# Performance work log

Hardware: AMD Instinct MI355X
Metric: run time of the kernel (lower is better)

Reference implementation:

```python
"""One inference step (1 trunk layer) of a hybrid chunk-causal streaming encoder.

Layer (sandwich norm, parallel gated branches):
  xn  = RMSNorm(x)
  z   = xn @ W_in  -> [lru_x | lru_gate | gmlp_u | gmlp_v | merge_gates]   (one combined input projection)
  A: Hawk RG-LRU branch: width-4 causal depthwise conv -> RG-LRU scan -> * gelu(lru_gate) -> W_br_a
  B: gMLP spatial gating: gelu(u) * (Ws_masked @ LN(gelu(v)) + b_s) over 128-position chunks, 8 channel groups -> W_br_b
  mix = (sigmoid(g_a) * o_a + sigmoid(g_b) * o_b) @ W_out      (one output projection)
  x  += RMSNorm(mix);  x += RMSNorm(SwiGLU(RMSNorm(x)))

Inputs:
  x_prompt          (BATCH, SEQ, D_MODEL)            first SEQ frames of new streams
  x_sample          (DEC_BATCH, DEC_SEQ, D_MODEL)    next frames of running streams (positions PAST_LEN..)
  state_rglru_h     (DEPTH, DEC_BATCH, D_RNN)        RG-LRU hidden state after PAST_LEN frames
  state_rglru_conv  (DEPTH, DEC_BATCH, CONV_W-1, D_RNN) last 3 conv input rows
  weights (leading DEPTH axis).
Outputs (tuple):
  y_prompt          (BATCH, SEQ, D_MODEL)
  y_sample          (DEC_BATCH, DEC_SEQ, D_MODEL)
  new_h_prompt      (DEPTH, BATCH, D_RNN)
  new_conv_prompt   (DEPTH, BATCH, CONV_W-1, D_RNN)
  new_h_sample      (DEPTH, DEC_BATCH, D_RNN)
  new_conv_sample   (DEPTH, DEC_BATCH, CONV_W-1, D_RNN)
  new_v_sample      (DEPTH, DEC_BATCH, DEC_SEQ, D_GMLP)  normalised gMLP v rows of the new partial chunk
"""
import jax, jax.numpy as jnp
from jax import lax

D_MODEL = 1024
BATCH = 16
SEQ = 2048
DEPTH = 1
DEC_BATCH = 16
DEC_SEQ = 32

CHUNK = 64
D_RNN = 1024
N_RNN_HEADS = 16
RNN_HEAD_DIM = D_RNN // N_RNN_HEADS
CONV_W = 4
LRU_C = 8.0
D_GMLP = 1024
N_GMLP_GROUPS = 8
GMLP_GROUP_DIM = D_GMLP // N_GMLP_GROUPS
MLP_CHUNK = 128
D_FF = ((8 * D_MODEL // 3 + 255) // 256) * 256
D_IN = 2 * D_RNN + 2 * D_GMLP + 2 * D_MODEL
EPS = 1e-6


def rmsnorm(x, g):
    xf = x.astype(jnp.float32)
    y = xf * lax.rsqrt(jnp.mean(xf * xf, axis=-1, keepdims=True) + EPS) * g.astype(jnp.float32)
    return y.astype(x.dtype)


def layernorm(x, g, b):
    xf = x.astype(jnp.float32)
    mu = jnp.mean(xf, axis=-1, keepdims=True)
    var = jnp.mean(jnp.square(xf - mu), axis=-1, keepdims=True)
    y = (xf - mu) * lax.rsqrt(var + EPS) * g.astype(jnp.float32) + b.astype(jnp.float32)
    return y.astype(x.dtype)


def causal_conv(x, prev, w, b):
    T = x.shape[1]
    xp = jnp.concatenate([prev.astype(x.dtype), x], axis=1)
    y = b + sum(xp[:, k:k + T] * w[k] for k in range(CONV_W))
    return y, xp[:, -(CONV_W - 1):]


def _lin_combine(left, right):
    a1, b1 = left
    a2, b2 = right
    return a1 * a2, a2 * b1 + b2


def rglru(x, h0, w_a, b_a, w_x, b_x, lam):
    B, T, _ = x.shape
    xh = x.reshape(B, T, N_RNN_HEADS, RNN_HEAD_DIM)
    r = jax.nn.sigmoid(jnp.einsum('bthi,hij->bthj', xh, w_a) + b_a).reshape(B, T, D_RNN)
    i = jax.nn.sigmoid(jnp.einsum('bthi,hij->bthj', xh, w_x) + b_x).reshape(B, T, D_RNN)
    log_a = -LRU_C * r.astype(jnp.float32) * jax.nn.softplus(-lam.astype(jnp.float32))
    a = jnp.exp(log_a)
    mult = jnp.sqrt(-jnp.expm1(2.0 * log_a))
    u = mult * (i * x).astype(jnp.float32)
    u = u.at[:, 0].add(a[:, 0] * h0.astype(jnp.float32))
    _, h = lax.associative_scan(_lin_combine, (a, u), axis=1)
    return h.astype(x.dtype), h[:, -1].astype(x.dtype)


def spatial_gate(v, w_s, b_s):
    B, T, _ = v.shape
    L = min(T, MLP_CHUNK)
    N = T // L
    vh = v.reshape(B, N, L, N_GMLP_GROUPS, GMLP_GROUP_DIM)
    pos = jnp.arange(L)
    mask = (pos[None, :] // CHUNK) <= (pos[:, None] // CHUNK)
    w = jnp.where(mask[None], w_s[:, :L, :L], jnp.zeros((), w_s.dtype))
    out = jnp.einsum('gpq,bnqgd->bnpgd', w, vh) + b_s[:, :L].T[None, None, :, :, None]
    return out.reshape(B, T, D_GMLP)


def layer(x, h0, conv_prev, g_pre_mix, w_in, conv_w, conv_b, w_a, b_a, w_x, b_x, lam,
          w_br_a, ln_g, ln_b, w_s, b_s, w_br_b, w_out, g_post_mix,
          g_pre_ffn, w_ffn_in, w_ffn_out, g_post_ffn):
    xn = rmsnorm(x, g_pre_mix)
    z = xn @ w_in
    xa, ga, u, v, gates = jnp.split(
        z, [D_RNN, 2 * D_RNN, 2 * D_RNN + D_GMLP, 2 * D_RNN + 2 * D_GMLP], axis=-1)
    xc, conv_new = causal_conv(xa, conv_prev, conv_w, conv_b)
    hseq, h_last = rglru(xc, h0, w_a, b_a, w_x, b_x, lam)
    o_a = (hseq * jax.nn.gelu(ga)) @ w_br_a
    vn = layernorm(jax.nn.gelu(v), ln_g, ln_b)
    o_b = (jax.nn.gelu(u) * spatial_gate(vn, w_s, b_s)) @ w_br_b
    g_a, g_b = jnp.split(jax.nn.sigmoid(gates), 2, axis=-1)
    mix = (g_a * o_a + g_b * o_b) @ w_out
    x = x + rmsnorm(mix, g_post_mix)
    hn = rmsnorm(x, g_pre_ffn)
    gate, up = jnp.split(hn @ w_ffn_in, 2, axis=-1)
    f = (jax.nn.silu(gate) * up) @ w_ffn_out
    x = x + rmsnorm(f, g_post_ffn)
    return x, h_last, conv_new, vn


def setup_inputs(seed: int = 0) -> dict:
    key = jax.random.key(seed)
    ks = jax.random.split(key, 32)
    f32 = jnp.float32

    def nrm(k, shape, scale):
        return jax.random.normal(k, shape, f32) * scale

    def gain(k, shape):
        return 1.0 + 0.05 * jax.random.normal(k, shape, f32)

    a0 = jax.random.uniform(ks[11], (DEPTH, D_RNN), f32, 0.9, 0.999)
    sp = -jnp.log(a0) / LRU_C
    lam = -jnp.log(jnp.expm1(sp))
    return {
        "x_prompt": nrm(ks[0], (BATCH, SEQ, D_MODEL), 1.0),
        "x_sample": nrm(ks[1], (DEC_BATCH, DEC_SEQ, D_MODEL), 1.0),
        "state_rglru_h": nrm(ks[2], (DEPTH, DEC_BATCH, D_RNN), 0.5),
        "state_rglru_conv": nrm(ks[3], (DEPTH, DEC_BATCH, CONV_W - 1, D_RNN), 1.0),
        "g_pre_mix": gain(ks[4], (DEPTH, D_MODEL)),
        "w_in": nrm(ks[5], (DEPTH, D_MODEL, D_IN), D_MODEL ** -0.5),
        "conv_w": nrm(ks[6], (DEPTH, CONV_W, D_RNN), CONV_W ** -0.5),
        "conv_b": nrm(ks[7], (DEPTH, D_RNN), 0.01),
        "w_a": nrm(ks[8], (DEPTH, N_RNN_HEADS, RNN_HEAD_DIM, RNN_HEAD_DIM), RNN_HEAD_DIM ** -0.5),
        "b_a": nrm(ks[9], (DEPTH, N_RNN_HEADS, RNN_HEAD_DIM), 0.01),
        "w_x": nrm(ks[10], (DEPTH, N_RNN_HEADS, RNN_HEAD_DIM, RNN_HEAD_DIM), RNN_HEAD_DIM ** -0.5),
        "b_x": nrm(ks[12], (DEPTH, N_RNN_HEADS, RNN_HEAD_DIM), 0.01),
        "lam": lam,
        "w_br_a": nrm(ks[13], (DEPTH, D_RNN, D_MODEL), D_RNN ** -0.5),
        "ln_g": gain(ks[14], (DEPTH, D_GMLP)),
        "ln_b": nrm(ks[15], (DEPTH, D_GMLP), 0.01),
        "w_s": nrm(ks[16], (DEPTH, N_GMLP_GROUPS, MLP_CHUNK, MLP_CHUNK), MLP_CHUNK ** -0.5),
        "b_s": gain(ks[17], (DEPTH, N_GMLP_GROUPS, MLP_CHUNK)),
        "w_br_b": nrm(ks[18], (DEPTH, D_GMLP, D_MODEL), D_GMLP ** -0.5),
        "w_out": nrm(ks[19], (DEPTH, D_MODEL, D_MODEL), D_MODEL ** -0.5),
        "g_post_mix": gain(ks[20], (DEPTH, D_MODEL)),
        "g_pre_ffn": gain(ks[21], (DEPTH, D_MODEL)),
        "w_ffn_in": nrm(ks[22], (DEPTH, D_MODEL, 2 * D_FF), D_MODEL ** -0.5),
        "w_ffn_out": nrm(ks[23], (DEPTH, D_FF, D_MODEL), D_FF ** -0.5),
        "g_post_ffn": gain(ks[24], (DEPTH, D_MODEL)),
    }


def reference(x_prompt, x_sample, state_rglru_h, state_rglru_conv,
              g_pre_mix, w_in, conv_w, conv_b, w_a, b_a, w_x, b_x, lam,
              w_br_a, ln_g, ln_b, w_s, b_s, w_br_b, w_out, g_post_mix,
              g_pre_ffn, w_ffn_in, w_ffn_out, g_post_ffn):
    xp = x_prompt
    xs = x_sample
    bp = x_prompt.shape[0]
    hp_list, cp_list, hs_list, cs_list, vs_list = [], [], [], [], []
    for l in range(DEPTH):
        params = (g_pre_mix[l], w_in[l], conv_w[l], conv_b[l], w_a[l], b_a[l], w_x[l], b_x[l], lam[l],
                  w_br_a[l], ln_g[l], ln_b[l], w_s[l], b_s[l], w_br_b[l], w_out[l], g_post_mix[l],
                  g_pre_ffn[l], w_ffn_in[l], w_ffn_out[l], g_post_ffn[l])
        h0_p = jnp.zeros((bp, D_RNN), xp.dtype)
        c0_p = jnp.zeros((bp, CONV_W - 1, D_RNN), xp.dtype)
        xp, hp, cp, _ = layer(xp, h0_p, c0_p, *params)
        xs, hs, cs, vs = layer(xs, state_rglru_h[l], state_rglru_conv[l], *params)
        hp_list.append(hp)
        cp_list.append(cp)
        hs_list.append(hs)
        cs_list.append(cs)
        vs_list.append(vs)
    new_h_prompt = jnp.stack(hp_list)
    new_conv_prompt = jnp.stack(cp_list)
    new_h_sample = jnp.stack(hs_list)
    new_conv_sample = jnp.stack(cs_list)
    new_v_sample = jnp.stack(vs_list)
    return (xp, xs, new_h_prompt, new_conv_prompt, new_h_sample, new_conv_sample, new_v_sample)
```

## Files before the change

kernel.hip:

```cpp
#include <hip/hip_runtime.h>
#include <cstdio>
#include <cstdint>

#ifndef MK_N_LAUNCHES
#define MK_N_LAUNCHES 1
#endif

namespace pg8 {
#define PG8_LAS __attribute__((address_space(3)))
typedef unsigned short bf16_t;
typedef short bf16x8 __attribute__((ext_vector_type(8)));
typedef float f32x4 __attribute__((ext_vector_type(4)));
typedef unsigned u32x4 __attribute__((ext_vector_type(4)));
constexpr int BM = 256, BK = 64, HALF = 128, HTB = HALF * BK * 2  , STAGE_BYTES = 8 * HTB, NXCD = 8, WGM = 8;

__host__ __device__ __forceinline__ int lds_byte(int r, int c) { const int st = (r >> 4) * 2 + (c >> 5), rr = r & 15, cc = c & 31, ob = rr * 64 + cc * 2; return st * 1024 + (ob ^ (((ob >> 9) & 1) << 5)); }
__host__ __device__ __forceinline__ void stage_rc(int b, int& R, int& C) { const int st = b / 1024, sb = b % 1024, swz = sb ^ (((sb >> 9) & 1) << 5); R = (st >> 1) * 16 + swz / 64; C = (st & 1) * 32 + (swz % 64) / 2; }
__host__ __device__ __forceinline__ int perm32(int rho) { const int n = rho >> 4, i = rho & 15; return 8 * (i >> 2) + 4 * n + (i & 3); }

struct Unit { int pm, pn; };
struct Gemm { const bf16_t* A; const bf16_t* Bt; int lda, ldb, K; };

struct StaticOrder {
    int nM, nN, nwg, G, c;
    __host__ __device__ void init(int M, int N, int G_, int c_) { nM = M / BM; nN = N / BM; nwg = nM * nN; G = G_; c = c_; }
    __host__ __device__ bool next(int i, Unit& u) const {
        const long L = (long)i * G + c; if (L >= nwg) return false;
        int wgid = (int)L; { const int q = nwg / NXCD, r = nwg % NXCD, xcd = wgid % NXCD, off = wgid / NXCD; wgid = (xcd < r ? xcd * (q + 1) : r * (q + 1) + (xcd - r) * q) + off; }
        const int nig = WGM * nN, gid = wgid / nig, fm = gid * WGM, gsz = (nM - fm) < WGM ? (nM - fm) : WGM;
        u.pm = fm + ((wgid % nig) % gsz); u.pn = (wgid % nig) / gsz; return true;
    }
    __device__ __forceinline__ void a_ready(const Unit&) const {}
    __device__ __forceinline__ void done(const Unit&) const {}
};

__device__ __forceinline__ unsigned cvt_pk_bf16(float lo, float hi) { unsigned r; asm volatile("v_cvt_pk_bf16_f32 %0, %1, %2" : "=v"(r) : "v"(lo), "v"(hi)); return r; }
__device__ __forceinline__ float bf_lo(unsigned w) { return __uint_as_float(w << 16); }
__device__ __forceinline__ float bf_hi(unsigned w) { return __uint_as_float(w & 0xffff0000u); }
__device__ __forceinline__ float sigmoid_f(float x) { return __builtin_amdgcn_rcpf(1.0f + __builtin_amdgcn_exp2f(-1.4426950408889634f * x)); }
__device__ __forceinline__ float gelu_tanh_f(float x) { const float t = x * (-2.3022081986f + -0.1029432446f * x * x); return x * __builtin_amdgcn_rcpf(1.0f + __builtin_amdgcn_exp2f(t)); }
__device__ __forceinline__ float silu_f(float x) { return x * sigmoid_f(x); }

struct EpiZ {
    static constexpr bool PERM = true, AFTER_DRAIN = false, HAS_MID = false; static constexpr int TMID = -1;
    bf16_t* Z; int ldc;
    __device__ __forceinline__ void mid(f32x4 (&)[2][2][4][2], const Unit&, int, int, int, int) const {}
    __device__ __forceinline__ void operator()(const f32x4 (&acc)[2][2][4][2], const Unit& u, int wr, int wc, int fr, int fq) const {
        int row0 = u.pm * BM + wr * 64 + fr; const int col0 = u.pn * BM + wc * 32 + 8 * fq; asm volatile("" : "+v"(row0));
        const int mode = u.pn < 4 ? 0 : (u.pn < 16 ? 1 : 2);
#pragma unroll
        for (int ai = 0; ai < 2; ++ai)
#pragma unroll
            for (int m = 0; m < 4; ++m) { bf16_t* rowp = Z + (size_t)(row0 + ai * HALF + m * 16) * ldc + col0;
#pragma unroll
                for (int bj = 0; bj < 2; ++bj) { f32x4 v0 = acc[ai][bj][m][0], v1 = acc[ai][bj][m][1];
                    if (mode == 1) {
#pragma unroll
                        for (int j = 0; j < 4; ++j) { v0[j] = gelu_tanh_f(v0[j]); v1[j] = gelu_tanh_f(v1[j]); } }
                    else if (mode == 2) {
#pragma unroll
                        for (int j = 0; j < 4; ++j) { v0[j] = sigmoid_f(v0[j]); v1[j] = sigmoid_f(v1[j]); } }
                    u32x4 w; w.x = cvt_pk_bf16(v0[0], v0[1]); w.y = cvt_pk_bf16(v0[2], v0[3]); w.z = cvt_pk_bf16(v1[0], v1[1]); w.w = cvt_pk_bf16(v1[2], v1[3]);
                    *(u32x4*)(rowp + bj * HALF) = w; } }
    }
};
struct EpiBf16 {
    static constexpr bool PERM = true, AFTER_DRAIN = false, HAS_MID = false; static constexpr int TMID = -1;
    bf16_t* O; int ldc;
    __device__ __forceinline__ void mid(f32x4 (&)[2][2][4][2], const Unit&, int, int, int, int) const {}
    __device__ __forceinline__ void operator()(const f32x4 (&acc)[2][2][4][2], const Unit& u, int wr, int wc, int fr, int fq) const {
        int row0 = u.pm * BM + wr * 64 + fr; const int col0 = u.pn * BM + wc * 32 + 8 * fq; asm volatile("" : "+v"(row0));
#pragma unroll
        for (int ai = 0; ai < 2; ++ai)
#pragma unroll
            for (int m = 0; m < 4; ++m) { bf16_t* rowp = O + (size_t)(row0 + ai * HALF + m * 16) * ldc + col0;
#pragma unroll
                for (int bj = 0; bj < 2; ++bj) { const f32x4 v0 = acc[ai][bj][m][0], v1 = acc[ai][bj][m][1];
                    u32x4 w; w.x = cvt_pk_bf16(v0[0], v0[1]); w.y = cvt_pk_bf16(v0[2], v0[3]); w.z = cvt_pk_bf16(v1[0], v1[1]); w.w = cvt_pk_bf16(v1[2], v1[3]);
                    *(u32x4*)(rowp + bj * HALF) = w; } }
    }
};
struct EpiGate {
    static constexpr bool PERM = true, AFTER_DRAIN = false, HAS_MID = true; static constexpr int TMID = 16;
    const bf16_t* Zg; int ldz;
    bf16_t* O; int ldc;
    __device__ __forceinline__ void mid(f32x4 (&acc)[2][2][4][2], const Unit& u, int wr, int wc, int fr, int fq) const {
        int row0 = u.pm * BM + wr * 64 + fr; const int col0 = u.pn * BM + wc * 32 + 8 * fq; asm volatile("" : "+v"(row0));
#pragma unroll
        for (int ai = 0; ai < 2; ++ai)
#pragma unroll
            for (int m = 0; m < 4; ++m) { const bf16_t* rowp = Zg + (size_t)(row0 + ai * HALF + m * 16) * ldz + col0;
#pragma unroll
                for (int bj = 0; bj < 2; ++bj) { const u32x4 ga = *(const u32x4*)(rowp + bj * HALF), gb = *(const u32x4*)(rowp + 1024 + bj * HALF);
                    f32x4 r0, r1;
                    r0[0] = bf_lo(ga.x) * __builtin_amdgcn_rcpf(fmaxf(bf_lo(gb.x), 1e-30f)); r0[1] = bf_hi(ga.x) * __builtin_amdgcn_rcpf(fmaxf(bf_hi(gb.x), 1e-30f));
                    r0[2] = bf_lo(ga.y) * __builtin_amdgcn_rcpf(fmaxf(bf_lo(gb.y), 1e-30f)); r0[3] = bf_hi(ga.y) * __builtin_amdgcn_rcpf(fmaxf(bf_hi(gb.y), 1e-30f));
                    r1[0] = bf_lo(ga.z) * __builtin_amdgcn_rcpf(fmaxf(bf_lo(gb.z), 1e-30f)); r1[1] = bf_hi(ga.z) * __builtin_amdgcn_rcpf(fmaxf(bf_hi(gb.z), 1e-30f));
                    r1[2] = bf_lo(ga.w) * __builtin_amdgcn_rcpf(fmaxf(bf_lo(gb.w), 1e-30f)); r1[3] = bf_hi(ga.w) * __builtin_amdgcn_rcpf(fmaxf(bf_hi(gb.w), 1e-30f));
                    acc[ai][bj][m][0] *= r0; acc[ai][bj][m][1] *= r1; } }
    }
    __device__ __forceinline__ void operator()(const f32x4 (&acc)[2][2][4][2], const Unit& u, int wr, int wc, int fr, int fq) const {
        int row0 = u.pm * BM + wr * 64 + fr; const int col0 = u.pn * BM + wc * 32 + 8 * fq; asm volatile("" : "+v"(row0));
#pragma unroll
        for (int ai = 0; ai < 2; ++ai)
#pragma unroll
            for (int m = 0; m < 4; ++m) { const size_t r = (size_t)(row0 + ai * HALF + m * 16);
#pragma unroll
                for (int bj = 0; bj < 2; ++bj) { const u32x4 gb = *(const u32x4*)(Zg + r * ldz + col0 + 1024 + bj * HALF);
                    f32x4 v0 = acc[ai][bj][m][0], v1 = acc[ai][bj][m][1];
                    v0[0] *= fmaxf(bf_lo(gb.x), 1e-30f); v0[1] *= fmaxf(bf_hi(gb.x), 1e-30f); v0[2] *= fmaxf(bf_lo(gb.y), 1e-30f); v0[3] *= fmaxf(bf_hi(gb.y), 1e-30f);
                    v1[0] *= fmaxf(bf_lo(gb.z), 1e-30f); v1[1] *= fmaxf(bf_hi(gb.z), 1e-30f); v1[2] *= fmaxf(bf_lo(gb.w), 1e-30f); v1[3] *= fmaxf(bf_hi(gb.w), 1e-30f);
                    u32x4 w; w.x = cvt_pk_bf16(v0[0], v0[1]); w.y = cvt_pk_bf16(v0[2], v0[3]); w.z = cvt_pk_bf16(v1[0], v1[1]); w.w = cvt_pk_bf16(v1[2], v1[3]);
                    *(u32x4*)(O + r * ldc + col0 + bj * HALF) = w; } }
    }
};
struct EpiSwiGLU {
    static constexpr bool PERM = true, AFTER_DRAIN = false, HAS_MID = false; static constexpr int TMID = -1;
    bf16_t* O; int ldc;
    __device__ __forceinline__ void mid(f32x4 (&)[2][2][4][2], const Unit&, int, int, int, int) const {}
    __device__ __forceinline__ void operator()(const f32x4 (&acc)[2][2][4][2], const Unit& u, int wr, int wc, int fr, int fq) const {
        int row0 = u.pm * BM + wr * 64 + fr; const int col0 = u.pn * HALF + wc * 32 + 8 * fq; asm volatile("" : "+v"(row0));
#pragma unroll
        for (int ai = 0; ai < 2; ++ai)
#pragma unroll
            for (int m = 0; m < 4; ++m) { bf16_t* rowp = O + (size_t)(row0 + ai * HALF + m * 16) * ldc + col0;
                f32x4 v0, v1;
#pragma unroll
                for (int j = 0; j < 4; ++j) { v0[j] = silu_f(acc[ai][0][m][0][j]) * acc[ai][1][m][0][j]; v1[j] = silu_f(acc[ai][0][m][1][j]) * acc[ai][1][m][1][j]; }
                u32x4 w; w.x = cvt_pk_bf16(v0[0], v0[1]); w.y = cvt_pk_bf16(v0[2], v0[3]); w.z = cvt_pk_bf16(v1[0], v1[1]); w.w = cvt_pk_bf16(v1[2], v1[3]);
                *(u32x4*)rowp = w; }
    }
};

template <class Epi, class Sched, bool ALIGN_EPI = false, bool SP2 = false>
__device__ __forceinline__ void gemm_phase(PG8_LAS unsigned char* lds, const Gemm g, const Sched& S, const Epi& E) {
    const int tid = threadIdx.x, wid = __builtin_amdgcn_readfirstlane(tid >> 6), lane = tid & 63, wr = wid >> 2, wc = wid & 3, fr = lane & 15, fq = lane >> 4;
    const int K = g.K, nt = K / BK;
    unsigned voffA[2], voffB[2];
#pragma unroll
    for (int i = 0; i < 2; ++i) { int R, C; stage_rc(tid * 16 + i * 8192, R, C); const int Rb = Epi::PERM ? ((R & ~31) + perm32(R & 31)) : R;
        voffA[i] = (unsigned)(R * g.lda + C) * 2u; voffB[i] = (unsigned)(Rb * g.ldb + C) * 2u; }
    const size_t kstep = (size_t)(BK * 2);
    const size_t hstepA = (size_t)HALF * g.lda * 2, hstepB = (size_t)HALF * g.ldb * 2;
    const size_t tstepA = 2 * hstepA, tstepB = 2 * hstepB;
    const unsigned ldsw = (unsigned)wid * 1024u;
    const int aoff = lds_byte(wr * 64 + fr, fq * 8), boff = lds_byte(wc * 32 + fr, fq * 8);
#define PG8_SA(b, h) (((b) * 2 + (h)) * HTB)
#define PG8_SB(b, h) ((4 + (b) * 2 + (h)) * HTB)
#define PG8_STAGE(bufoff, gbase, voff) do { _Pragma("unroll") for (int _i = 0; _i < 2; ++_i) \
        __builtin_amdgcn_global_load_lds((const unsigned*)((const char*)(gbase) + (voff)[_i]), (PG8_LAS unsigned*)(lds + (bufoff) + ldsw + _i * 8192), 16, 0, 0); } while (0)
#define PG8_LDA(dst, b, h) do { _Pragma("unroll") for (int m = 0; m < 4; ++m) _Pragma("unroll") for (int k = 0; k < 2; ++k) dst[m][k] = *(const PG8_LAS bf16x8*)(lds + PG8_SA(b, h) + aoff + m * 2048 + k * 1024); } while (0)
#define PG8_LDB(dst, b, h) do { _Pragma("unroll") for (int n = 0; n < 2; ++n) _Pragma("unroll") for (int k = 0; k < 2; ++k) dst[n][k] = *(const PG8_LAS bf16x8*)(lds + PG8_SB(b, h) + boff + n * 2048 + k * 1024); } while (0)
#define PG8_MMA(ai, bj, At, Bt) do { __builtin_amdgcn_s_setprio(1); _Pragma("unroll") for (int m = 0; m < 4; ++m) _Pragma("unroll") for (int n = 0; n < 2; ++n) _Pragma("unroll") for (int k = 0; k < 2; ++k) \
        acc[ai][bj][m][n] = __builtin_amdgcn_mfma_f32_16x16x32_bf16(Bt[n][k], At[m][k], acc[ai][bj][m][n], 0, 0, 0); __builtin_amdgcn_s_setprio(0); } while (0)
#define PG8_WAIT_V(n) asm volatile("s_waitcnt vmcnt(" #n ")" ::: "memory")
#define PG8_WAIT_L(n) asm volatile("s_waitcnt lgkmcnt(" #n ")" ::: "memory")
#define PG8_BAR __builtin_amdgcn_s_barrier()
#define PG8_SCHED __builtin_amdgcn_sched_barrier(0)
// ... 328 lines not shown
            for (int rr = 0; rr < 2; ++rr) { const int tl = 2 * tr + rr, t = t0 + tl; float xc[8];
#pragma unroll
                for (int e = 0; e < 8; ++e) xc[e] = cbv[e] + cw[0][e] * f[rr][e] + cw[1][e] * f[rr + 1][e] + cw[2][e] * f[rr + 2][e] + cw[3][e] * f[rr + 3][e];
                *(LAS f32x4*)(XC + tl * 64 + cg * 8) = (f32x4){xc[0], xc[1], xc[2], xc[3]}; *(LAS f32x4*)(XC + tl * 64 + cg * 8 + 4) = (f32x4){xc[4], xc[5], xc[6], xc[7]};
                v4u pw; pw.x = pk2(xc[0], xc[1]); pw.y = pk2(xc[2], xc[3]); pw.z = pk2(xc[4], xc[5]); pw.w = pk2(xc[6], xc[7]);
                *(LAS v4u*)(XCB + tl * 72 + cg * 8) = pw;
                if (t >= T - 3 && t < T) { float* oc = out_conv + (size_t)(t - (T - 3)) * DM + ch0;
                    *(GAS f32x4*)oc = (f32x4){f[rr + 3][0], f[rr + 3][1], f[rr + 3][2], f[rr + 3][3]}; *(GAS f32x4*)(oc + 4) = (f32x4){f[rr + 3][4], f[rr + 3][5], f[rr + 3][6], f[rr + 3][7]}; }
            }
        }
        __syncthreads();
        if (tb * 32 < nrows) {
            f32x16 accr, acci;
#pragma unroll
            for (int i = 0; i < 16; ++i) { accr[i] = 0.f; acci[i] = 0.f; }
#pragma unroll
            for (int ks = 0; ks < 4; ++ks) { const bf16x8 A = *(const LAS bf16x8*)(XCB + (tb * 32 + (lane & 31)) * 72 + ks * 16 + hi * 8);
                accr = __builtin_amdgcn_mfma_f32_32x32x16_bf16(A, Br[ks], accr, 0, 0, 0);
                acci = __builtin_amdgcn_mfma_f32_32x32x16_bf16(A, Bi[ks], acci, 0, 0, 0); }
#pragma unroll
            for (int rg = 0; rg < 16; ++rg) { const int tl = tb * 32 + (rg & 3) + 8 * (rg >> 2) + 4 * hi;
                const float xcv = XC[tl * 64 + jl];
                const float r = pg8::sigmoid_f(accr[rg] + ba), ig = pg8::sigmoid_f(acci[rg] + bx);
                const float l2a = cA * r;
                const float av = __builtin_amdgcn_exp2f(l2a);
                const float y = l2a * 1.3862943611198906f;
                const float ser = -y * (1.0f + y * (0.5f + y * (0.16666667f + y * (0.041666668f + y * (0.0083333338f + y * 0.0013888889f)))));
                const float om = (y > -0.25f) ? ser : (1.0f - av * av);
                const float uv = sqrtf(om) * (ig * xcv);
                AS[tl * 64 + jl] = av; US[tl * 64 + jl] = uv; }
        }
        __syncthreads();
        if (seg * 16 < nrows) { float Ap = 1.f, Bp = 0.f;
#pragma unroll
            for (int s = 0; s < 16; ++s) { const float av = AS[(seg * 16 + s) * 64 + sc], uv = US[(seg * 16 + s) * 64 + sc]; Bp = av * Bp + uv; Ap *= av; }
            SEGA[seg * 64 + sc] = Ap; SEGB[seg * 64 + sc] = Bp; }
        __syncthreads();
        if (seg * 16 < nrows) { float h = CAR[par * 64 + sc];
            for (int sg = 0; sg < seg; ++sg) h = SEGA[sg * 64 + sc] * h + SEGB[sg * 64 + sc];
#pragma unroll
            for (int s = 0; s < 16; ++s) { const int tl = seg * 16 + s; h = AS[tl * 64 + sc] * h + US[tl * 64 + sc]; US[tl * 64 + sc] = h;
                if (t0 + tl == T - 1) out_h[hd * 64 + sc] = h; }
            if (seg == 7) CAR[(par ^ 1) * 64 + sc] = h; }
        __syncthreads();
#pragma unroll
        for (int rr = 0; rr < 2; ++rr) { const int tl = 2 * tr + rr;
            if (tl < nrows) { bf16* zp = Z + (size_t)(row0 + t0 + tl) * DIN + 1024 + ch0; const v4u w = *(const GAS v4u*)zp;
                const f32x4 h0v = *(const LAS f32x4*)(US + tl * 64 + cg * 8), h1v = *(const LAS f32x4*)(US + tl * 64 + cg * 8 + 4);
                v4u o; o.x = pk2(h0v.x * bflo(w.x), h0v.y * bfhi(w.x)); o.y = pk2(h0v.z * bflo(w.y), h0v.w * bfhi(w.y));
                o.z = pk2(h1v.x * bflo(w.z), h1v.y * bfhi(w.z)); o.w = pk2(h1v.z * bflo(w.w), h1v.w * bfhi(w.w));
                *(GAS v4u*)zp = o; } }
    }
}

__device__ __forceinline__ int vt_off(int d, int q) { return d * 256 + ((((q >> 3) ^ (d & 15) ^ ((d >> 4) & 7)) & 15) << 4) + (q & 7) * 2; }
__device__ __forceinline__ void p2b_item(Frame& F, const Args& a, int item) {
    LAS unsigned char* lds = F.lds;
    LAS unsigned char* VT = lds;
    LAS float* ST = (LAS float*)(lds + 32768);
    bf16* Z = (bf16*)(a.ws + WS_Z);
    const int tid = F.tid, lane = F.lane, wave = F.wave;
    const bool sample = item >= MP / 128;
    const int row0 = item * 128;
    const bf16* Wm = (const bf16*)(a.ws + (sample ? WS_WSS : WS_WSM));
    __syncthreads();
    for (int rr = 0; rr < 16; ++rr) { const int q = wave * 16 + rr; const bf16* zp = Z + (size_t)(row0 + q) * DIN + 3072;
        const v4u w0 = *(const GAS v4u*)(zp + lane * 8), w1 = *(const GAS v4u*)(zp + 512 + lane * 8);
        float v[16]; v[0] = bflo(w0.x); v[1] = bfhi(w0.x); v[2] = bflo(w0.y); v[3] = bfhi(w0.y); v[4] = bflo(w0.z); v[5] = bfhi(w0.z); v[6] = bflo(w0.w); v[7] = bfhi(w0.w);
        v[8] = bflo(w1.x); v[9] = bfhi(w1.x); v[10] = bflo(w1.y); v[11] = bfhi(w1.y); v[12] = bflo(w1.z); v[13] = bfhi(w1.z); v[14] = bflo(w1.w); v[15] = bfhi(w1.w);
        float s = 0.f;
#pragma unroll
        for (int e = 0; e < 16; ++e) s += v[e];
        const float mean = wave_sum(s) * (1.f / 1024.f); float s2 = 0.f;
#pragma unroll
        for (int e = 0; e < 16; ++e) { const float d = v[e] - mean; s2 += d * d; }
        const float rstd = 1.0f / sqrtf(wave_sum(s2) * (1.f / 1024.f) + EPS);
        if (lane == 0) { ST[q * 2] = mean; ST[q * 2 + 1] = rstd; } }
    __syncthreads();
    const int cchunk = tid & 15, qg = tid >> 4;
    const int db = wave & 3, pb0 = (wave >> 2) * 2, hi = lane >> 5;
    for (int g = 0; g < 8; ++g) {
        { const int d0 = cchunk * 8, col = g * 128 + d0;
          const f32x4 g0 = *(const GAS f32x4*)(a.in[I_LNG] + col), g1 = *(const GAS f32x4*)(a.in[I_LNG] + col + 4), b0 = *(const GAS f32x4*)(a.in[I_LNB] + col), b1 = *(const GAS f32x4*)(a.in[I_LNB] + col + 4);
          const float lg[8] = {g0.x, g0.y, g0.z, g0.w, g1.x, g1.y, g1.z, g1.w}, lb[8] = {b0.x, b0.y, b0.z, b0.w, b1.x, b1.y, b1.z, b1.w};
          float vn[4][8];
#pragma unroll
          for (int r = 0; r < 4; ++r) { const int q = qg * 4 + r; const v4u w = *(const GAS v4u*)(Z + (size_t)(row0 + q) * DIN + 3072 + col);
              const float mean = ST[q * 2], rstd = ST[q * 2 + 1];
              const float x[8] = {bflo(w.x), bfhi(w.x), bflo(w.y), bfhi(w.y), bflo(w.z), bfhi(w.z), bflo(w.w), bfhi(w.w)};
#pragma unroll
              for (int e = 0; e < 8; ++e) vn[r][e] = (x[e] - mean) * rstd * lg[e] + lb[e];
              if (sample) { float* ov = a.out + O_VS + (size_t)(row0 - MP + q) * DM + col;
                  *(GAS f32x4*)ov = (f32x4){vn[r][0], vn[r][1], vn[r][2], vn[r][3]}; *(GAS f32x4*)(ov + 4) = (f32x4){vn[r][4], vn[r][5], vn[r][6], vn[r][7]}; } }
#pragma unroll
          for (int e = 0; e < 8; ++e) { v2u o; o.x = pk2(vn[0][e], vn[1][e]); o.y = pk2(vn[2][e], vn[3][e]); *(LAS v2u*)(VT + vt_off(d0 + e, qg * 4)) = o; } }
        __syncthreads();
        { f32x16 acc[2];
#pragma unroll
          for (int i = 0; i < 16; ++i) { acc[0][i] = 0.f; acc[1][i] = 0.f; }
          const bf16* wg = Wm + (size_t)g * 16384;
          const int kmax = (!sample && pb0 == 0) ? 4 : 8;
          const int d = db * 32 + (lane & 31);
          for (int ks = 0; ks < kmax; ++ks) { const bf16x8 A = *(const LAS bf16x8*)(VT + vt_off(d, ks * 16 + hi * 8));
#pragma unroll
              for (int pi = 0; pi < 2; ++pi) { const bf16x8 B = *(const GAS bf16x8*)(wg + ((pb0 + pi) * 32 + (lane & 31)) * 128 + ks * 16 + hi * 8);
                  acc[pi] = __builtin_amdgcn_mfma_f32_32x32x16_bf16(A, B, acc[pi], 0, 0, 0); } }
#pragma unroll
          for (int pi = 0; pi < 2; ++pi) { const int p = (pb0 + pi) * 32 + (lane & 31); const float bs = a.in[I_BS][g * 128 + (sample ? (p & 31) : p)];
              bf16* zrow = Z + (size_t)(row0 + p) * DIN + 2048 + g * 128 + db * 32 + 4 * hi;
#pragma unroll
              for (int rq = 0; rq < 4; ++rq) { bf16* zp = zrow + 8 * rq; const v2u w = *(const GAS v2u*)zp;
                  v2u o; o.x = pk2((acc[pi][rq * 4 + 0] + bs) * bflo(w.x), (acc[pi][rq * 4 + 1] + bs) * bfhi(w.x)); o.y = pk2((acc[pi][rq * 4 + 2] + bs) * bflo(w.y), (acc[pi][rq * 4 + 3] + bs) * bfhi(w.y));
                  *(GAS v2u*)zp = o; } } }
        __syncthreads();
    }
}

__device__ __forceinline__ void p5_rows(Frame& F, const Args& a) {
    const int gw = F.vcu * NWAVES + F.wave, NGW = F.G * NWAVES, lane = F.lane;
    const bf16* MIX = (const bf16*)(a.ws + WS_MIX); bf16* HN = (bf16*)(a.ws + WS_XN);
    f32x4 g1[4], g2[4];
#pragma unroll
    for (int j = 0; j < 4; ++j) { g1[j] = ((const GAS f32x4*)a.in[I_GPOST])[lane + 64 * j]; g2[j] = ((const GAS f32x4*)a.in[I_GFFN])[lane + 64 * j]; }
    for (int m = gw; m < M; m += NGW) { const GAS f32x4* xr = (const GAS f32x4*)xrow_ptr(a, m) + lane; const GAS v2u* mr = (const GAS v2u*)(MIX + (size_t)m * DM) + lane;
        f32x4 x[4], mx[4]; float s = 0.f;
#pragma unroll
        for (int j = 0; j < 4; ++j) { x[j] = xr[64 * j]; const v2u w = mr[64 * j]; mx[j] = (f32x4){bflo(w.x), bfhi(w.x), bflo(w.y), bfhi(w.y)};
            s += (mx[j].x * mx[j].x + mx[j].y * mx[j].y) + (mx[j].z * mx[j].z + mx[j].w * mx[j].w); }
        const float r1 = 1.0f / sqrtf(wave_sum(s) * (1.f / DM) + EPS); float s2 = 0.f;
#pragma unroll
        for (int j = 0; j < 4; ++j) { x[j] = x[j] + mx[j] * r1 * g1[j]; s2 += (x[j].x * x[j].x + x[j].y * x[j].y) + (x[j].z * x[j].z + x[j].w * x[j].w); }
        const float r2 = 1.0f / sqrtf(wave_sum(s2) * (1.f / DM) + EPS);
        GAS v2u* o8 = (GAS v2u*)(HN + (size_t)m * DM) + lane;
#pragma unroll
        for (int j = 0; j < 4; ++j) { const f32x4 h = x[j] * r2 * g2[j]; v2u o; o.x = pk2(h.x, h.y); o.y = pk2(h.z, h.w); o8[64 * j] = o; } }
}
__device__ __forceinline__ void p8_rows(Frame& F, const Args& a) {
    const int gw = F.vcu * NWAVES + F.wave, NGW = F.G * NWAVES, lane = F.lane;
    const bf16* MIX = (const bf16*)(a.ws + WS_MIX); const bf16* FF = (const bf16*)(a.ws + WS_F);
    f32x4 g1[4], g3[4];
#pragma unroll
    for (int j = 0; j < 4; ++j) { g1[j] = ((const GAS f32x4*)a.in[I_GPOST])[lane + 64 * j]; g3[j] = ((const GAS f32x4*)a.in[I_GPF])[lane + 64 * j]; }
    for (int m = gw; m < M; m += NGW) { const GAS f32x4* xr = (const GAS f32x4*)xrow_ptr(a, m) + lane; const GAS v2u* mr = (const GAS v2u*)(MIX + (size_t)m * DM) + lane; const GAS v2u* fr = (const GAS v2u*)(FF + (size_t)m * DM) + lane;
        f32x4 x[4], mx[4], fx[4]; float s = 0.f, sf = 0.f;
#pragma unroll
        for (int j = 0; j < 4; ++j) { x[j] = xr[64 * j]; const v2u w = mr[64 * j]; mx[j] = (f32x4){bflo(w.x), bfhi(w.x), bflo(w.y), bfhi(w.y)}; const v2u wf = fr[64 * j]; fx[j] = (f32x4){bflo(wf.x), bfhi(wf.x), bflo(wf.y), bfhi(wf.y)};
            s += (mx[j].x * mx[j].x + mx[j].y * mx[j].y) + (mx[j].z * mx[j].z + mx[j].w * mx[j].w); sf += (fx[j].x * fx[j].x + fx[j].y * fx[j].y) + (fx[j].z * fx[j].z + fx[j].w * fx[j].w); }
        const float r1 = 1.0f / sqrtf(wave_sum(s) * (1.f / DM) + EPS), r3 = 1.0f / sqrtf(wave_sum(sf) * (1.f / DM) + EPS);
        GAS f32x4* o = (GAS f32x4*)(a.out + O_Y + (size_t)m * DM) + lane;
#pragma unroll
        for (int j = 0; j < 4; ++j) o[64 * j] = x[j] + mx[j] * r1 * g1[j] + fx[j] * r3 * g3[j]; }
}

__global__ void __launch_bounds__(NWAVES * 64, 2) hawk_fwd(Args args) {
    extern __shared__ __attribute__((aligned(16))) unsigned char lds[];
    Frame F;
    F.lds = (LAS unsigned char*)lds;
    F.MISC = (volatile LAS unsigned*)(F.lds + MISC_OFF);
    F.tid = threadIdx.x; F.lane = F.tid & 63; F.wave = __builtin_amdgcn_readfirstlane(F.tid >> 6);
    F.G = gridDim.x; { const int bx = blockIdx.x; F.vcu = (F.G % 8 == 0) ? (bx % 8) * (F.G / 8) + bx / 8 : bx; }
    unsigned char* ws = args.ws;
    F.ctl = (gu32*)(ws + WS_CTL);
    for (int u = F.tid; u < (LDS_BYTES - LDSCTL_OFF) / 4; u += NWAVES * 64) ((LAS unsigned*)(F.lds + LDSCTL_OFF))[u] = 0u;
    __syncthreads();
    XcdBarrier bar; bar.bar = (unsigned*)(F.ctl + CW_BAR); bar.x = 0; bar.st = nullptr;
    if (N_LAUNCHES != PER_PHASE) bar = xcd_barrier_post((unsigned*)(F.ctl + CW_BAR), F.MISC + 8);
#define GRID_BAR() do { if (N_LAUNCHES != PER_PHASE) xcd_barrier(bar); } while (0)
    const int lo = args.ph_lo, hi = args.ph_hi;
#define IN(k) (lo <= (k) && (k) < hi)
#define BOTH(k) (IN(k) && IN((k) + 1))
    bf16* XN = (bf16*)(ws + WS_XN); bf16* Z = (bf16*)(ws + WS_Z);

    if (IN(0)) { p0_prologue(F, args); if (BOTH(0)) GRID_BAR(); }

    if (IN(1)) {
        pg8::Gemm g{XN, (const bf16*)(ws + WS_W1), DM, DM, DM}; pg8::StaticOrder S; S.init(M, DIN, F.G, (int)blockIdx.x);
        pg8::EpiZ E{Z, DIN};
        pg8::gemm_phase<pg8::EpiZ, pg8::StaticOrder, PG8_ALIGN, PG8_SP2>(F.lds + RING_OFF, g, S, E);
        if (BOTH(1)) GRID_BAR();
    }
    if (IN(2)) {
        for (int it = blockIdx.x; it < 2 * NB * 16; it += F.G) {
            if (it < NB * 16) { const int b = it >> 4, hd = it & 15;
                p2a_item(F, args, b * SEQ, SEQ, hd, nullptr, nullptr, args.out + O_HP + (size_t)b * DM, args.out + O_CP + (size_t)b * 3 * DM); }
            else { const int b = (it - NB * 16) >> 4, hd = it & 15;
                p2a_item(F, args, MP + b * DEC_T, DEC_T, hd, args.in[I_SH] + (size_t)b * DM, args.in[I_SC] + (size_t)b * 3 * DM, args.out + O_HS + (size_t)b * DM, args.out + O_CS + (size_t)b * 3 * DM); }
        }
        for (int it = blockIdx.x; it < M / 128; it += F.G) p2b_item(F, args, it);
        if (BOTH(2)) GRID_BAR();
    }
    if (IN(3)) {
        pg8::Gemm g{Z + 1024, (const bf16*)(ws + WS_W2), DIN, 2048, 2048}; pg8::StaticOrder S; S.init(M, DM, F.G, (int)blockIdx.x);
        pg8::EpiGate E{Z + 4096, DIN, XN, DM};
        pg8::gemm_phase<pg8::EpiGate, pg8::StaticOrder, PG8_ALIGN, PG8_SP2>(F.lds + RING_OFF, g, S, E);
        if (BOTH(3)) GRID_BAR();
    }
    if (IN(4)) {
        pg8::Gemm g{XN, (const bf16*)(ws + WS_W3), DM, DM, DM}; pg8::StaticOrder S; S.init(M, DM, F.G, (int)blockIdx.x);
        pg8::EpiBf16 E{(bf16*)(ws + WS_MIX), DM};
        pg8::gemm_phase<pg8::EpiBf16, pg8::StaticOrder, PG8_ALIGN, PG8_SP2>(F.lds + RING_OFF, g, S, E);
        if (BOTH(4)) GRID_BAR();
    }
    if (IN(5)) { p5_rows(F, args); if (BOTH(5)) GRID_BAR(); }
    if (IN(6)) {
        pg8::Gemm g{XN, (const bf16*)(ws + WS_W4), DM, DM, DM}; pg8::StaticOrder S; S.init(M, DFF2, F.G, (int)blockIdx.x);
        pg8::EpiSwiGLU E{(bf16*)(ws + WS_FIN), DFF};
        pg8::gemm_phase<pg8::EpiSwiGLU, pg8::StaticOrder, PG8_ALIGN, PG8_SP2>(F.lds + RING_OFF, g, S, E);
        if (BOTH(6)) GRID_BAR();
    }
    if (IN(7)) {
        pg8::Gemm g{(const bf16*)(ws + WS_FIN), (const bf16*)(ws + WS_W5), DFF, DFF, DFF}; pg8::StaticOrder S; S.init(M, DM, F.G, (int)blockIdx.x);
        pg8::EpiBf16 E{(bf16*)(ws + WS_F), DM};
        pg8::gemm_phase<pg8::EpiBf16, pg8::StaticOrder, PG8_ALIGN, PG8_SP2>(F.lds + RING_OFF, g, S, E);
        if (BOTH(7)) GRID_BAR();
    }
    if (IN(8)) { p8_rows(F, args); }
#undef IN
#undef BOTH
#undef GRID_BAR
}

extern "C" void kernel_launch(void* const* d_in, const int* in_sizes, int n_in, void* d_out, int out_size, void* d_ws, size_t ws_size, hipStream_t stream) {
    static int grid = 0;
    if (grid == 0) {
        if (n_in != N_IN || in_sizes[0] != MP * DM || (size_t)out_size != O_END || ws_size < WS_END) {
            fprintf(stderr, "kernel_launch: shape mismatch (n_in %d, in0 %d, out %d, ws %zu; need ws >= %zu); nothing launched\n", n_in, n_in > 0 ? in_sizes[0] : -1, out_size, ws_size, (size_t)WS_END); grid = -1; return; }
        int dev = 0, cus = 0, per_cu = 0;
        if (hipGetDevice(&dev) != hipSuccess || hipDeviceGetAttribute(&cus, hipDeviceAttributeMultiprocessorCount, dev) != hipSuccess) { fprintf(stderr, "kernel_launch: device query failed\n"); grid = -1; return; }
        if (hipFuncSetAttribute((const void*)hawk_fwd, hipFuncAttributeMaxDynamicSharedMemorySize, LDS_BYTES) != hipSuccess) { fprintf(stderr, "kernel_launch: hipFuncSetAttribute failed\n"); grid = -1; return; }
        if (hipOccupancyMaxActiveBlocksPerMultiprocessor(&per_cu, (const void*)hawk_fwd, NWAVES * 64, LDS_BYTES) != hipSuccess || per_cu < 1) {
            fprintf(stderr, "kernel_launch: occupancy query reports %d workgroups per CU; nothing launched\n", per_cu); (void)hipGetLastError(); grid = -1; return; }
        grid = cus;
    }
    if (grid < 0) return;
    if (hipMemsetAsync((char*)d_ws + WS_CTL, 0, CTL_ZERO_BYTES, stream) != hipSuccess) { fprintf(stderr, "kernel_launch: memset failed\n"); return; }
    Args a{};
    for (int i = 0; i < N_IN; ++i) a.in[i] = (const float*)d_in[i];
    a.out = (float*)d_out; a.ws = (unsigned char*)d_ws;
    for (int li = 0; li < N_LAUNCHES; ++li) {
        a.ph_lo = (N_LAUNCHES == PER_PHASE) ? li : 0; a.ph_hi = (N_LAUNCHES == PER_PHASE) ? li + 1 : PER_PHASE; a.li = li;
        hipLaunchKernelGGL(hawk_fwd, dim3(grid), dim3(NWAVES * 64), LDS_BYTES, stream, a);
        const hipError_t le = hipPeekAtLastError();
        if (le != hipSuccess) { fprintf(stderr, "kernel_launch: launch %d failed: %s\n", li, hipGetErrorName(le)); break; }
    }
}
```

Baseline: 1.714 ms.

## Split decode-row GEMMs into a split-K small GEMM and add phase-doubling probe

Phases 3, 4 and 7 now run the big tiled GEMM only over the prompt rows (MP), and handle the 512 decode rows with a new split-K MFMA kernel. In that kernel each of 8 waves takes a K slice, and the partial sums are reduced through LDS with the same epilogue fused in. This is meant to stop the decode rows from padding out a mostly-empty 256-row tile in the main GEMM, and to give that small M more parallelism. It also adds a PROBE_DOUBLE macro that reruns a chosen phase for timing; it is disabled by default. The cost is an extra pass per phase with LDS reductions and sync barriers.

```diff
diff --git a/kernel.hip b/kernel.hip
--- a/kernel.hip
+++ b/kernel.hip
@@ -4,6 +4,9 @@
 
 #ifndef MK_N_LAUNCHES
 #define MK_N_LAUNCHES 1
+#endif
+#ifndef PROBE_DOUBLE
+#define PROBE_DOUBLE -1
 #endif
 
 namespace pg8 {
@@ -638,6 +641,70 @@
         for (int j = 0; j < 4; ++j) o[64 * j] = x[j] + mx[j] * r1 * g1[j] + fx[j] * r3 * g3[j]; }
 }
 
+template <int MODE, int NSTEPS>
+__device__ __forceinline__ void small_gemm(Frame& F, const bf16* A, int lda, const bf16* Bt, int ldb, int K, int ntn, bf16* O, int ldo, const bf16* Zg) {
+    LAS float* RED = (LAS float*)F.lds;
+    const int tid = F.tid, lane = F.lane, wave = F.wave, hi = lane >> 5, l31 = lane & 31;
+    const int KS = NSTEPS * 16; (void)K;
+    const int ntasks = 8 * ntn;
+    for (int task = blockIdx.x; task < ntasks; task += F.G) {
+        const int mt = task & 7, nt = task >> 3;
+        const int r0 = MP + mt * 64;
+        int br0, br1;
+        if (MODE == 3) { const int j0 = nt * 32; br0 = 256 * (j0 >> 7) + (j0 & 127); br1 = br0 + 128; } else { br0 = nt * 64; br1 = br0 + 32; }
+        const bf16* pa0 = A + (size_t)(r0 + l31) * lda + wave * KS + hi * 8; const bf16* pa1 = pa0 + (size_t)32 * lda;
+        const bf16* pb0 = Bt + (size_t)(br0 + l31) * ldb + wave * KS + hi * 8; const bf16* pb1 = Bt + (size_t)(br1 + l31) * ldb + wave * KS + hi * 8;
+        f32x16 acc[2][2];
+#pragma unroll
+        for (int i = 0; i < 16; ++i) { acc[0][0][i] = 0.f; acc[0][1][i] = 0.f; acc[1][0][i] = 0.f; acc[1][1][i] = 0.f; }
+#define SG_BATCH(NS, KO) do { bf16x8 a0[NS], a1[NS], b0[NS], b1[NS]; \
+            _Pragma("unroll") for (int s = 0; s < (NS); ++s) { const int ko = (KO) + s * 16; \
+                a0[s] = *(const GAS bf16x8*)(pa0 + ko); a1[s] = *(const GAS bf16x8*)(pa1 + ko); b0[s] = *(const GAS bf16x8*)(pb0 + ko); b1[s] = *(const GAS bf16x8*)(pb1 + ko); } \
+            _Pragma("unroll") for (int s = 0; s < (NS); ++s) { \
+                acc[0][0] = __builtin_amdgcn_mfma_f32_32x32x16_bf16(a0[s], b0[s], acc[0][0], 0, 0, 0); acc[0][1] = __builtin_amdgcn_mfma_f32_32x32x16_bf16(a0[s], b1[s], acc[0][1], 0, 0, 0); \
+                acc[1][0] = __builtin_amdgcn_mfma_f32_32x32x16_bf16(a1[s], b0[s], acc[1][0], 0, 0, 0); acc[1][1] = __builtin_amdgcn_mfma_f32_32x32x16_bf16(a1[s], b1[s], acc[1][1], 0, 0, 0); } } while (0)
+        if (NSTEPS == 8) { SG_BATCH(8, 0); }
+        else if (NSTEPS == 16) { SG_BATCH(8, 0); SG_BATCH(8, 128); }
+        else { SG_BATCH(8, 0); SG_BATCH(8, 128); SG_BATCH(6, 256); }
+#undef SG_BATCH
+        __syncthreads();
+#pragma unroll
+        for (int i = 0; i < 2; ++i)
+#pragma unroll
+            for (int j = 0; j < 2; ++j)
+#pragma unroll
+                for (int rg = 0; rg < 16; ++rg) RED[wave * 4096 + (i * 32 + (rg & 3) + 8 * (rg >> 2) + 4 * hi) * 64 + j * 32 + l31] = acc[i][j][rg];
+        __syncthreads();
+        if (MODE == 3) { const int row = tid >> 3, q = tid & 7; f32x4 g = (f32x4){0.f, 0.f, 0.f, 0.f}, u = g;
+#pragma unroll
+            for (int w = 0; w < 8; ++w) { g += *(const LAS f32x4*)(RED + w * 4096 + row * 64 + q * 4); u += *(const LAS f32x4*)(RED + w * 4096 + row * 64 + 32 + q * 4); }
+            v2u o; o.x = pk2(pg8::silu_f(g.x) * u.x, pg8::silu_f(g.y) * u.y); o.y = pk2(pg8::silu_f(g.z) * u.z, pg8::silu_f(g.w) * u.w);
+            *(GAS v2u*)(O + (size_t)(r0 + row) * ldo + nt * 32 + q * 4) = o;
+        } else { const int row = tid >> 3, c8 = (tid & 7) * 8, col = nt * 64 + c8; float v[8];
+            if (MODE == 1) { f32x4 a0 = (f32x4){0.f, 0.f, 0.f, 0.f}, a1 = a0, b0 = a0, b1 = a0;
+#pragma unroll
+                for (int w = 0; w < 4; ++w) { a0 += *(const LAS f32x4*)(RED + w * 4096 + row * 64 + c8); a1 += *(const LAS f32x4*)(RED + w * 4096 + row * 64 + c8 + 4);
+                    b0 += *(const LAS f32x4*)(RED + (w + 4) * 4096 + row * 64 + c8); b1 += *(const LAS f32x4*)(RED + (w + 4) * 4096 + row * 64 + c8 + 4); }
+                const v4u ga = *(const GAS v4u*)(Zg + (size_t)(r0 + row) * DIN + col), gb = *(const GAS v4u*)(Zg + (size_t)(r0 + row) * DIN + 1024 + col);
+                v[0] = bflo(ga.x) * a0.x + bflo(gb.x) * b0.x; v[1] = bfhi(ga.x) * a0.y + bfhi(gb.x) * b0.y; v[2] = bflo(ga.y) * a0.z + bflo(gb.y) * b0.z; v[3] = bfhi(ga.y) * a0.w + bfhi(gb.y) * b0.w;
+                v[4] = bflo(ga.z) * a1.x + bflo(gb.z) * b1.x; v[5] = bfhi(ga.z) * a1.y + bfhi(gb.z) * b1.y; v[6] = bflo(ga.w) * a1.z + bflo(gb.w) * b1.z; v[7] = bfhi(ga.w) * a1.w + bfhi(gb.w) * b1.w;
+            } else { f32x4 s0 = (f32x4){0.f, 0.f, 0.f, 0.f}, s1 = s0;
+#pragma unroll
+                for (int w = 0; w < 8; ++w) { s0 += *(const LAS f32x4*)(RED + w * 4096 + row * 64 + c8); s1 += *(const LAS f32x4*)(RED + w * 4096 + row * 64 + c8 + 4); }
+                v[0] = s0.x; v[1] = s0.y; v[2] = s0.z; v[3] = s0.w; v[4] = s1.x; v[5] = s1.y; v[6] = s1.z; v[7] = s1.w;
+                if (MODE == 0) { const int pn = col >> 8;
+                    if (pn >= 4 && pn < 16) {
+#pragma unroll
+                        for (int e = 0; e < 8; ++e) v[e] = pg8::gelu_tanh_f(v[e]); }
+                    else if (pn >= 16) {
+#pragma unroll
+                        for (int e = 0; e < 8; ++e) v[e] = pg8::sigmoid_f(v[e]); } } }
+            v4u o; o.x = pk2(v[0], v[1]); o.y = pk2(v[2], v[3]); o.z = pk2(v[4], v[5]); o.w = pk2(v[6], v[7]);
+            *(GAS v4u*)(O + (size_t)(r0 + row) * ldo + col) = o; }
+    }
+    __syncthreads();
+}
+
 __global__ void __launch_bounds__(NWAVES * 64, 2) hawk_fwd(Args args) {
     extern __shared__ __attribute__((aligned(16))) unsigned char lds[];
     Frame F;
@@ -657,14 +724,25 @@
 #define BOTH(k) (IN(k) && IN((k) + 1))
     bf16* XN = (bf16*)(ws + WS_XN); bf16* Z = (bf16*)(ws + WS_Z);
 
-    if (IN(0)) { p0_prologue(F, args); if (BOTH(0)) GRID_BAR(); }
-
-    if (IN(1)) {
-        pg8::Gemm g{XN, (const bf16*)(ws + WS_W1), DM, DM, DM}; pg8::StaticOrder S; S.init(M, DIN, F.G, (int)blockIdx.x);
-        pg8::EpiZ E{Z, DIN};
-        pg8::gemm_phase<pg8::EpiZ, pg8::StaticOrder, PG8_ALIGN, PG8_SP2>(F.lds + RING_OFF, g, S, E);
-        if (BOTH(1)) GRID_BAR();
-    }
+#define PH0() do { p0_prologue(F, args); } while (0)
+#define PH1() do { pg8::Gemm g{XN, (const bf16*)(ws + WS_W1), DM, DM, DM}; pg8::StaticOrder S; S.init(M, DIN, F.G, (int)blockIdx.x); pg8::EpiZ E{Z, DIN}; \
+        pg8::gemm_phase<pg8::EpiZ, pg8::StaticOrder, PG8_ALIGN, PG8_SP2>(F.lds + RING_OFF, g, S, E); } while (0)
+#define PH3() do { pg8::Gemm g{Z + 1024, (const bf16*)(ws + WS_W2), DIN, 2048, 2048}; pg8::StaticOrder S; S.init(MP, DM, F.G, (int)blockIdx.x); pg8::EpiGate E{Z + 4096, DIN, XN, DM}; \
+        pg8::gemm_phase<pg8::EpiGate, pg8::StaticOrder, PG8_ALIGN, PG8_SP2>(F.lds + RING_OFF, g, S, E); \
+        small_gemm<1, 16>(F, Z + 1024, DIN, (const bf16*)(ws + WS_W2), 2048, 2048, DM / 64, XN, DM, Z + 4096); } while (0)
+#define PH4() do { pg8::Gemm g{XN, (const bf16*)(ws + WS_W3), DM, DM, DM}; pg8::StaticOrder S; S.init(MP, DM, F.G, (int)blockIdx.x); pg8::EpiBf16 E{(bf16*)(ws + WS_MIX), DM}; \
+        pg8::gemm_phase<pg8::EpiBf16, pg8::StaticOrder, PG8_ALIGN, PG8_SP2>(F.lds + RING_OFF, g, S, E); \
+        small_gemm<2, 8>(F, XN, DM, (const bf16*)(ws + WS_W3), DM, DM, DM / 64, (bf16*)(ws + WS_MIX), DM, nullptr); } while (0)
+#define PH5() do { p5_rows(F, args); } while (0)
+#define PH6() do { pg8::Gemm g{XN, (const bf16*)(ws + WS_W4), DM, DM, DM}; pg8::StaticOrder S; S.init(M, DFF2, F.G, (int)blockIdx.x); pg8::EpiSwiGLU E{(bf16*)(ws + WS_FIN), DFF}; \
+        pg8::gemm_phase<pg8::EpiSwiGLU, pg8::StaticOrder, PG8_ALIGN, PG8_SP2>(F.lds + RING_OFF, g, S, E); } while (0)
+#define PH7() do { pg8::Gemm g{(const bf16*)(ws + WS_FIN), (const bf16*)(ws + WS_W5), DFF, DFF, DFF}; pg8::StaticOrder S; S.init(MP, DM, F.G, (int)blockIdx.x); pg8::EpiBf16 E{(bf16*)(ws + WS_F), DM}; \
+        pg8::gemm_phase<pg8::EpiBf16, pg8::StaticOrder, PG8_ALIGN, PG8_SP2>(F.lds + RING_OFF, g, S, E); \
+        small_gemm<2, 22>(F, (const bf16*)(ws + WS_FIN), DFF, (const bf16*)(ws + WS_W5), DFF, DFF, DM / 64, (bf16*)(ws + WS_F), DM, nullptr); } while (0)
+#define PH8() do { p8_rows(F, args); } while (0)
+#define RUN(k, PH) do { if (IN(k)) { PH(); if (PROBE_DOUBLE == (k)) { GRID_BAR(); PH(); } if (BOTH(k)) GRID_BAR(); } } while (0)
+    RUN(0, PH0);
+    RUN(1, PH1);
     if (IN(2)) {
         for (int it = blockIdx.x; it < 2 * NB * 16; it += F.G) {
             if (it < NB * 16) { const int b = it >> 4, hd = it & 15;
@@ -675,32 +753,12 @@
         for (int it = blockIdx.x; it < M / 128; it += F.G) p2b_item(F, args, it);
         if (BOTH(2)) GRID_BAR();
     }
-    if (IN(3)) {
-        pg8::Gemm g{Z + 1024, (const bf16*)(ws + WS_W2), DIN, 2048, 2048}; pg8::StaticOrder S; S.init(M, DM, F.G, (int)blockIdx.x);
-        pg8::EpiGate E{Z + 4096, DIN, XN, DM};
-        pg8::gemm_phase<pg8::EpiGate, pg8::StaticOrder, PG8_ALIGN, PG8_SP2>(F.lds + RING_OFF, g, S, E);
-        if (BOTH(3)) GRID_BAR();
-    }
-    if (IN(4)) {
-        pg8::Gemm g{XN, (const bf16*)(ws + WS_W3), DM, DM, DM}; pg8::StaticOrder S; S.init(M, DM, F.G, (int)blockIdx.x);
-        pg8::EpiBf16 E{(bf16*)(ws + WS_MIX), DM};
-        pg8::gemm_phase<pg8::EpiBf16, pg8::StaticOrder, PG8_ALIGN, PG8_SP2>(F.lds + RING_OFF, g, S, E);
-        if (BOTH(4)) GRID_BAR();
-    }
-    if (IN(5)) { p5_rows(F, args); if (BOTH(5)) GRID_BAR(); }
-    if (IN(6)) {
-        pg8::Gemm g{XN, (const bf16*)(ws + WS_W4), DM, DM, DM}; pg8::StaticOrder S; S.init(M, DFF2, F.G, (int)blockIdx.x);
-        pg8::EpiSwiGLU E{(bf16*)(ws + WS_FIN), DFF};
-        pg8::gemm_phase<pg8::EpiSwiGLU, pg8::StaticOrder, PG8_ALIGN, PG8_SP2>(F.lds + RING_OFF, g, S, E);
-        if (BOTH(6)) GRID_BAR();
-    }
-    if (IN(7)) {
-        pg8::Gemm g{(const bf16*)(ws + WS_FIN), (const bf16*)(ws + WS_W5), DFF, DFF, DFF}; pg8::StaticOrder S; S.init(M, DM, F.G, (int)blockIdx.x);
-        pg8::EpiBf16 E{(bf16*)(ws + WS_F), DM};
-        pg8::gemm_phase<pg8::EpiBf16, pg8::StaticOrder, PG8_ALIGN, PG8_SP2>(F.lds + RING_OFF, g, S, E);
-        if (BOTH(7)) GRID_BAR();
-    }
-    if (IN(8)) { p8_rows(F, args); }
+    RUN(3, PH3);
+    RUN(4, PH4);
+    RUN(5, PH5);
+    RUN(6, PH6);
+    RUN(7, PH7);
+    RUN(8, PH8);
 #undef IN
 #undef BOTH
 #undef GRID_BAR
```

After: 1.622 ms. -5.4%, faster.
